# Kernel optimization log

Hardware: AMD Instinct MI355X
Metric: run time of the kernel (lower is better)

Reference implementation:

```python
import math
import jax
import jax.numpy as jnp
from jax import lax

D_MODEL = 1024
BATCH = 2
SEQ = 16384
DEPTH = 4

N_NSA_HEADS = 8
N_KV_HEADS = 2
GQA_GROUP = N_NSA_HEADS // N_KV_HEADS
HEAD_DIM = 64
NSA_WIDTH = N_NSA_HEADS * HEAD_DIM
KV_WIDTH = N_KV_HEADS * HEAD_DIM
N_BRANCHES = 3
N_GATES = N_BRANCHES * N_NSA_HEADS
CMP_BLOCK = 32
CMP_STRIDE = 16
CMP_HIDDEN = 4 * HEAD_DIM
SLC_BLOCK = 64
SLC_TOPK = 16
N_LOCAL_BLOCKS = 2
WINDOW = 512
Q_BLOCK = 128
GMLP_WIDTH = D_MODEL - NSA_WIDTH
N_GMLP_GROUPS = 8
GMLP_GROUP_DIM = GMLP_WIDTH // N_GMLP_GROUPS
GMLP_CHUNK = 128
IN_WIDTH = NSA_WIDTH + 6 * KV_WIDTH + N_GATES + 2 * GMLP_WIDTH
D_FF = ((8 * D_MODEL + 3 * 256 - 1) // (3 * 256)) * 256
N_BUCKETS = 32
REL_MAX_DISTANCE = 128
RMS_EPS = 1e-6
LN_EPS = 1e-5


def rms_norm(x, g):
    xf = x.astype(jnp.float32)
    y = xf * lax.rsqrt(jnp.mean(xf * xf, axis=-1, keepdims=True) + RMS_EPS)
    return (y * g.astype(jnp.float32)).astype(x.dtype)


def layer_norm(x, g, b):
    xf = x.astype(jnp.float32)
    mu = jnp.mean(xf, axis=-1, keepdims=True)
    var = jnp.mean(jnp.square(xf - mu), axis=-1, keepdims=True)
    y = (xf - mu) * lax.rsqrt(var + LN_EPS)
    return (y * g.astype(jnp.float32) + b.astype(jnp.float32)).astype(x.dtype)


def t5_bucket(dist):
    n = jnp.maximum(dist, 0)
    max_exact = N_BUCKETS // 2
    nf = jnp.maximum(n, max_exact).astype(jnp.float32)
    large = max_exact + (jnp.log(nf / max_exact) / math.log(REL_MAX_DISTANCE / max_exact)
                         * (N_BUCKETS - max_exact)).astype(jnp.int32)
    return jnp.where(n < max_exact, n, jnp.minimum(large, N_BUCKETS - 1))


def bias_shared(table, dist):
    b = table.astype(jnp.float32)[t5_bucket(dist)]
    return b.transpose(2, 0, 1).reshape(N_KV_HEADS, GQA_GROUP, *dist.shape)


def bias_grouped(table, dist):
    tab = table.astype(jnp.float32).reshape(N_BUCKETS, N_KV_HEADS, GQA_GROUP)
    b = jax.vmap(lambda t, d: t[d], in_axes=(1, 1), out_axes=1)(tab, t5_bucket(dist))
    return b.transpose(0, 1, 4, 2, 3)


def masked_softmax(logits, mask):
    lg = jnp.where(mask, logits.astype(jnp.float32), -jnp.inf)
    m = jnp.max(lg, axis=-1, keepdims=True)
    m = jnp.where(jnp.isfinite(m), m, 0.0)
    e = jnp.where(mask, jnp.exp(lg - m), 0.0)
    return e / jnp.maximum(jnp.sum(e, axis=-1, keepdims=True), 1e-30)


def compress_tokens(t, pos_emb, w1, w2):
    B, G, S, dh = t.shape
    r = CMP_BLOCK // CMP_STRIDE
    n_chunks = S // CMP_STRIDE
    n_cmp = n_chunks - r + 1
    chunks = t.reshape(B, G, n_chunks, CMP_STRIDE, dh)
    blocks = jnp.concatenate([chunks[:, :, i:i + n_cmp] for i in range(r)], axis=3)
    blocks = (blocks + pos_emb).reshape(B, G, n_cmp, CMP_BLOCK * dh)
    return jax.nn.gelu(blocks @ w1) @ w2


gather_blocks = jax.vmap(jax.vmap(lambda blocks, ix: blocks[ix]))


def nsa_gmlp_mixer(h, w_in, cmp_pos_k, cmp_w1_k, cmp_w2_k, cmp_pos_v, cmp_w1_v, cmp_w2_v,
                   gmlp_ln_g, gmlp_ln_b, gmlp_w_s, gmlp_b_s, w_out, rel_bias):
    B, S, _ = h.shape
    G, R, dh = N_KV_HEADS, GQA_GROUP, HEAD_DIM
    proj = jnp.einsum("bsd,de->bse", h, w_in)
    sizes = [NSA_WIDTH] + [KV_WIDTH] * 6 + [N_GATES, GMLP_WIDTH]
    points = [sum(sizes[:i + 1]) for i in range(len(sizes))]
    q, k_c, v_c, k_s, v_s, k_w, v_w, gate_logits, u, v = jnp.split(proj, points, axis=-1)

    def heads_kv(t):
        return t.reshape(B, S, G, dh).transpose(0, 2, 1, 3)

    q = q.reshape(B, S, G, R, dh).transpose(0, 2, 3, 1, 4) * (HEAD_DIM ** -0.5)
    gates = jax.nn.sigmoid(gate_logits.astype(jnp.float32)).reshape(B, S, G, R, N_BRANCHES)
    gates = gates.transpose(0, 2, 3, 1, 4)

    kc = compress_tokens(heads_kv(k_c), cmp_pos_k, cmp_w1_k, cmp_w2_k)
    vc = compress_tokens(heads_kv(v_c), cmp_pos_v, cmp_w1_v, cmp_w2_v)
    n_cmp = kc.shape[2]
    cmp_start = jnp.arange(n_cmp, dtype=jnp.int32) * CMP_STRIDE
    cmp_end = cmp_start + (CMP_BLOCK - 1)

    n_slc = S // SLC_BLOCK
    ks_blocks = heads_kv(k_s).reshape(B, G, n_slc, SLC_BLOCK, dh)
    vs_blocks = heads_kv(v_s).reshape(B, G, n_slc, SLC_BLOCK, dh)
    slc_start = jnp.arange(n_slc, dtype=jnp.int32) * SLC_BLOCK
    ov = (jnp.minimum(cmp_start[:, None] + CMP_BLOCK, slc_start[None, :] + SLC_BLOCK)
          - jnp.maximum(cmp_start[:, None], slc_start[None, :]))
    overlap = jnp.maximum(ov, 0).astype(jnp.float32) / CMP_BLOCK
    k_sel = min(SLC_TOPK, n_slc)

    pad = ((0, 0), (0, 0), (WINDOW, 0), (0, 0))
    kw_pad = jnp.pad(heads_kv(k_w), pad)
    vw_pad = jnp.pad(heads_kv(v_w), pad)

    def query_block(qi):
        s0 = qi * Q_BLOCK
        tq = s0 + jnp.arange(Q_BLOCK, dtype=jnp.int32)
        qb = lax.dynamic_slice_in_dim(q, s0, Q_BLOCK, axis=3)
        gb = lax.dynamic_slice_in_dim(gates, s0, Q_BLOCK, axis=3)

        d_c = tq[:, None] - cmp_end[None, :]
        lg_c = jnp.einsum("bgrqd,bgkd->bgrqk", qb, kc).astype(jnp.float32) + bias_shared(rel_bias, d_c)
        p_c = masked_softmax(lg_c, d_c >= 0)
        o_c = jnp.einsum("bgrqk,bgkd->bgrqd", p_c.astype(vc.dtype), vc)

        imp = jnp.einsum("bgrqk,kn->bgqn", p_c, overlap)
        jq = (tq // SLC_BLOCK)[:, None]
        blk = jnp.arange(n_slc, dtype=jnp.int32)[None, :]
        forced = (blk == 0) | ((blk <= jq) & (blk > jq - N_LOCAL_BLOCKS))
        score = jnp.where(forced, jnp.inf, jnp.where(blk <= jq, imp, -jnp.inf))
        _, idx = lax.top_k(score, k_sel)
        kb = gather_blocks(ks_blocks, idx).reshape(B, G, Q_BLOCK, k_sel * SLC_BLOCK, dh)
        vb = gather_blocks(vs_blocks, idx).reshape(B, G, Q_BLOCK, k_sel * SLC_BLOCK, dh)
        key_pos = (idx[..., None] * SLC_BLOCK + jnp.arange(SLC_BLOCK, dtype=jnp.int32)
                   ).reshape(B, G, Q_BLOCK, k_sel * SLC_BLOCK)
        d_s = tq[None, None, :, None] - key_pos
        lg_s = jnp.einsum("bgrqd,bgqkd->bgrqk", qb, kb).astype(jnp.float32) + bias_grouped(rel_bias, d_s)
        p_s = masked_softmax(lg_s, (d_s >= 0)[:, :, None])
        o_s = jnp.einsum("bgrqk,bgqkd->bgrqd", p_s.astype(vb.dtype), vb)

        kwb = lax.dynamic_slice_in_dim(kw_pad, s0, WINDOW + Q_BLOCK, axis=2)
        vwb = lax.dynamic_slice_in_dim(vw_pad, s0, WINDOW + Q_BLOCK, axis=2)
        kpos = s0 - WINDOW + jnp.arange(WINDOW + Q_BLOCK, dtype=jnp.int32)
        d_w = tq[:, None] - kpos[None, :]
        mask_w = (d_w >= 0) & (d_w < WINDOW) & (kpos[None, :] >= 0)
        lg_w = jnp.einsum("bgrqd,bgkd->bgrqk", qb, kwb).astype(jnp.float32) + bias_shared(rel_bias, d_w)
        p_w = masked_softmax(lg_w, mask_w)
        o_w = jnp.einsum("bgrqk,bgkd->bgrqd", p_w.astype(vwb.dtype), vwb)

        o = gb[..., 0:1] * o_c + gb[..., 1:2] * o_s + gb[..., 2:3] * o_w
        return o.astype(h.dtype)

    o = lax.map(query_block, jnp.arange(S // Q_BLOCK, dtype=jnp.int32))
    nsa_out = o.transpose(1, 0, 4, 2, 3, 5).reshape(B, S, NSA_WIDTH)

    z_u = jax.nn.gelu(u)
    z_v = layer_norm(jax.nn.gelu(v), gmlp_ln_g, gmlp_ln_b)
    n_chunks = S // GMLP_CHUNK
    zv = z_v.reshape(B, n_chunks, GMLP_CHUNK, N_GMLP_GROUPS, GMLP_GROUP_DIM)
    causal = jnp.tril(jnp.ones((GMLP_CHUNK, GMLP_CHUNK), dtype=bool))
    w_s = jnp.where(causal, gmlp_w_s, 0.0).astype(zv.dtype)
    sv = jnp.einsum("gts,bnsgd->bntgd", w_s, zv) + gmlp_b_s.T[None, None, :, :, None]
    gm = (z_u.reshape(B, n_chunks, GMLP_CHUNK, N_GMLP_GROUPS, GMLP_GROUP_DIM) * sv).reshape(B, S, GMLP_WIDTH)

    mixed = jnp.concatenate([nsa_out, gm.astype(h.dtype)], axis=-1)
    return jnp.einsum("bse,ed->bsd", mixed, w_out)


def swiglu_ffn(h, w_gate_up, w_down):
    gate, up = jnp.split(jnp.einsum("bsd,df->bsf", h, w_gate_up), 2, axis=-1)
    return jnp.einsum("bsf,fd->bsd", jax.nn.silu(gate) * up, w_down)


def setup_inputs(seed: int = 0) -> dict:
    key = jax.random.key(seed)
    ks = jax.random.split(key, 20)
    f32 = jnp.float32
    L = DEPTH

    def nrm(k, shape, scale):
        return jax.random.normal(k, shape, f32) * scale

    def gain(k, shape):
        return 1.0 + 0.05 * jax.random.normal(k, shape, f32)

    return {
        "x": nrm(ks[0], (BATCH, SEQ, D_MODEL), 1.0),
        "rel_bias": nrm(ks[1], (N_BUCKETS, N_NSA_HEADS), 0.5),
        "norm_mix_pre": gain(ks[2], (L, D_MODEL)),
        "norm_mix_post": gain(ks[3], (L, D_MODEL)),
        "norm_ffn_pre": gain(ks[4], (L, D_MODEL)),
        "norm_ffn_post": gain(ks[5], (L, D_MODEL)),
        "w_in": nrm(ks[6], (L, D_MODEL, IN_WIDTH), D_MODEL ** -0.5),
        "cmp_pos_k": nrm(ks[7], (L, CMP_BLOCK, HEAD_DIM), 0.1),
        "cmp_w1_k": nrm(ks[8], (L, CMP_BLOCK * HEAD_DIM, CMP_HIDDEN), (CMP_BLOCK * HEAD_DIM) ** -0.5),
        "cmp_w2_k": nrm(ks[9], (L, CMP_HIDDEN, HEAD_DIM), CMP_HIDDEN ** -0.5),
        "cmp_pos_v": nrm(ks[10], (L, CMP_BLOCK, HEAD_DIM), 0.1),
        "cmp_w1_v": nrm(ks[11], (L, CMP_BLOCK * HEAD_DIM, CMP_HIDDEN), (CMP_BLOCK * HEAD_DIM) ** -0.5),
        "cmp_w2_v": nrm(ks[12], (L, CMP_HIDDEN, HEAD_DIM), CMP_HIDDEN ** -0.5),
        "gmlp_ln_g": gain(ks[13], (L, GMLP_WIDTH)),
        "gmlp_ln_b": nrm(ks[14], (L, GMLP_WIDTH), 0.02),
        "gmlp_w_s": nrm(ks[15], (L, N_GMLP_GROUPS, GMLP_CHUNK, GMLP_CHUNK), GMLP_CHUNK ** -0.5),
        "gmlp_b_s": gain(ks[16], (L, N_GMLP_GROUPS, GMLP_CHUNK)),
        "w_out": nrm(ks[17], (L, D_MODEL, D_MODEL), D_MODEL ** -0.5),
        "w_gate_up": nrm(ks[18], (L, D_MODEL, 2 * D_FF), D_MODEL ** -0.5),
        "w_down": nrm(ks[19], (L, D_FF, D_MODEL), D_FF ** -0.5),
    }


def reference(x, rel_bias, norm_mix_pre, norm_mix_post, norm_ffn_pre, norm_ffn_post, w_in,
              cmp_pos_k, cmp_w1_k, cmp_w2_k, cmp_pos_v, cmp_w1_v, cmp_w2_v,
              gmlp_ln_g, gmlp_ln_b, gmlp_w_s, gmlp_b_s, w_out, w_gate_up, w_down):
    h = x
    for l in range(DEPTH):
        mix = nsa_gmlp_mixer(rms_norm(h, norm_mix_pre[l]), w_in[l],
                             cmp_pos_k[l], cmp_w1_k[l], cmp_w2_k[l],
                             cmp_pos_v[l], cmp_w1_v[l], cmp_w2_v[l],
                             gmlp_ln_g[l], gmlp_ln_b[l], gmlp_w_s[l], gmlp_b_s[l],
                             w_out[l], rel_bias)
        h = h + rms_norm(mix, norm_mix_post[l])
        ffn = swiglu_ffn(rms_norm(h, norm_ffn_pre[l]), w_gate_up[l], w_down[l])
        h = h + rms_norm(ffn, norm_ffn_post[l])
    return h
```

## Files before the change

### kernel.hip

```cpp
#include <hip/hip_runtime.h>
#include <hip/hip_cooperative_groups.h>
#include <cstdio>
#include <cstdint>
namespace cg = cooperative_groups;

#define LAS __attribute__((address_space(3)))
typedef unsigned short bf16_t;
typedef short bf16x8 __attribute__((ext_vector_type(8)));
typedef short s16x4 __attribute__((ext_vector_type(4)));
typedef float f32x2 __attribute__((ext_vector_type(2)));
typedef float f32x4 __attribute__((ext_vector_type(4)));
typedef float f32x16 __attribute__((ext_vector_type(16)));
typedef unsigned u32x2 __attribute__((ext_vector_type(2)));
typedef unsigned u32x4 __attribute__((ext_vector_type(4)));
typedef long l64x2 __attribute__((ext_vector_type(2)));

#ifndef REP_PA
#define REP_PA 1
#endif
#ifndef REP_PB
#define REP_PB 1
#endif
#ifndef REP_PC
#define REP_PC 1
#endif
#ifndef REP_PD
#define REP_PD 1
#endif
#ifndef REP_PF
#define REP_PF 1
#endif
#ifndef REP_PG
#define REP_PG 1
#endif
#ifndef SYNC_REP
#define SYNC_REP 1
#endif
#define GSYNC() do { for (int _r = 0; _r < SYNC_REP; ++_r) xcd_barrier((unsigned*)P_ws(p), (volatile LAS unsigned*)(lds + LDS_BYTES - 64)); } while (0)
#ifndef NSA_ENABLE
#define NSA_ENABLE 1
#endif

constexpr int NB = 2, S = 16384, DM = 1024, DEPTH = 4, MT = NB * S;
constexpr int INW = 2328, NINP = 2560, DFF = 2816, NGU = 2 * DFF;
constexpr int NCMP = 1024;
constexpr float RMS_EPS = 1e-6f, LN_EPS = 1e-5f;
constexpr float LOG2E = 1.4426950408889634f;
constexpr float QSCALE = 0.125f * LOG2E;
constexpr int NWAVES = 8, NTHREADS = 512;
constexpr int LDS_BYTES = 147456;

constexpr size_t MiB = 1u << 20;
constexpr size_t WS_W = 1 * MiB, W_LAYER = 26 * MiB;
constexpr size_t W_IN = 0, W_OUT = 5 * MiB, W_GU = 7 * MiB, W_DN = 18 * MiB, W_C1K = 23 * MiB + 512 * 1024, W_C1V = 24 * MiB + 512 * 1024,
                 W_C2K = 25 * MiB + 512 * 1024, W_C2V = W_C2K + 64 * 1024, W_CBK = W_C2V + 64 * 1024, W_CBV = W_CBK + 4096;
constexpr size_t WS_AN = 105 * MiB;
constexpr size_t WS_R1 = 169 * MiB;
constexpr size_t R_Q = 0, R_ZU = 32 * MiB, R_ZV = 64 * MiB, R_KC = 96 * MiB, R_VC = 105 * MiB, R_KS = 114 * MiB, R_VST = 122 * MiB, R_KW = 130 * MiB,
                 R_VWT = 138 * MiB, R_GATES = 146 * MiB, R_HID = 150 * MiB, R_KCMP = 154 * MiB, R_VCMPT = 155 * MiB;
constexpr size_t WS_MIX = 345 * MiB;
constexpr size_t WS_HB = WS_MIX + 64 * MiB;
constexpr size_t WS_RS = 256 * 1024;
constexpr size_t WS_END = 473 * MiB;

struct Params {
    const float* in[20];
    float* out;
    unsigned char* ws;
};

typedef const __attribute__((address_space(4))) unsigned char* kargp_t;
__device__ __forceinline__ void* karg_ld(int byte_off) {
    kargp_t k = (kargp_t)__builtin_amdgcn_kernarg_segment_ptr();
    int off = byte_off; asm volatile("" : "+s"(off));
    return *(void* const __attribute__((address_space(4)))*)(k + off);
}
__device__ __forceinline__ const float* P_in(const Params&, int i) { return (const float*)karg_ld(8 * i); }
__device__ __forceinline__ float* P_out(const Params&) { return (float*)karg_ld(160); }
__device__ __forceinline__ unsigned char* P_ws(const Params&) { return (unsigned char*)karg_ld(168); }
__device__ __forceinline__ unsigned cvt_pk_bf16(float lo, float hi) { unsigned r; asm volatile("v_cvt_pk_bf16_f32 %0, %1, %2" : "=v"(r) : "v"(lo), "v"(hi)); return r; }
__device__ __forceinline__ float fast_exp2(float x) { return __builtin_amdgcn_exp2f(x); }
__device__ __forceinline__ float fast_rcp(float x) { return __builtin_amdgcn_rcpf(x); }
__device__ __forceinline__ float gelu_tanh(float x) { const float u = x + 0.044715f * x * x * x; return x * fast_rcp(1.0f + fast_exp2(-2.3022081982f * u)); }
__device__ __forceinline__ float silu_f(float x) { return x * fast_rcp(1.0f + fast_exp2(-LOG2E * x)); }
__device__ __forceinline__ float sigmoid_f(float x) { return fast_rcp(1.0f + fast_exp2(-LOG2E * x)); }
__device__ __forceinline__ float wave_sum(float v) {
#pragma unroll
    for (int o = 1; o < 64; o <<= 1) v += __shfl_xor(v, o);
    return v;
}
__device__ __forceinline__ float wave_max(float v) {
#pragma unroll
    for (int o = 1; o < 64; o <<= 1) v = fmaxf(v, __shfl_xor(v, o));
    return v;
}
template <int CTRL> __device__ __forceinline__ float dpp_f(float x) { return __builtin_bit_cast(float, __builtin_amdgcn_mov_dpp(__builtin_bit_cast(int, x), CTRL, 0xf, 0xf, true)); }
__device__ __forceinline__ float xhalf_max(float x) { auto t = __builtin_amdgcn_permlane32_swap(__float_as_uint(x), __float_as_uint(x), false, false); return fmaxf(__uint_as_float(t[0]), __uint_as_float(t[1])); }
__device__ __forceinline__ float xhalf_sum(float x) { auto t = __builtin_amdgcn_permlane32_swap(__float_as_uint(x), __float_as_uint(x), false, false); return __uint_as_float(t[0]) + __uint_as_float(t[1]); }
__device__ __forceinline__ float quad_sum(float x) { x += dpp_f<0xB1>(x); x += dpp_f<0x4E>(x); return x; }
__device__ __forceinline__ float wave_max_fast(float x) {
    x = fmaxf(x, dpp_f<0xB1>(x)); x = fmaxf(x, dpp_f<0x4E>(x)); x = fmaxf(x, dpp_f<0x141>(x)); x = fmaxf(x, dpp_f<0x128>(x));
    auto s = __builtin_amdgcn_permlane16_swap(__float_as_uint(x), __float_as_uint(x), false, false); x = fmaxf(__uint_as_float(s[0]), __uint_as_float(s[1]));
    return xhalf_max(x);
// ... 91 lines not shown
        const int row0 = u.pm * BM + wr * 64 + fr;
#pragma unroll
        for (int bj = 0; bj < 2; ++bj) {
            const int col0 = bj * HALF + wc * 32 + 8 * fq;
            const f32x4 b0 = *(const f32x4*)(cbias + col0), b1 = *(const f32x4*)(cbias + col0 + 4);
#pragma unroll
            for (int ai = 0; ai < 2; ++ai)
#pragma unroll
                for (int m = 0; m < 4; ++m) {
                    const f32x4 v0 = acc[ai][bj][m][0] + b0, v1 = acc[ai][bj][m][1] + b1;
                    u32x4 w;
                    w.x = cvt_pk_bf16(gelu_tanh(v0[0]), gelu_tanh(v0[1])); w.y = cvt_pk_bf16(gelu_tanh(v0[2]), gelu_tanh(v0[3]));
                    w.z = cvt_pk_bf16(gelu_tanh(v1[0]), gelu_tanh(v1[1])); w.w = cvt_pk_bf16(gelu_tanh(v1[2]), gelu_tanh(v1[3]));
                    *(u32x4*)(hid + (size_t)(row0 + ai * HALF + m * 16) * 256 + col0) = w;
                }
        }
    }
};

struct EpiIn {
    static constexpr bool PERM = true;
    unsigned char* r1;
    const float* rs;
    __device__ __forceinline__ void operator()(const f32x4 (&acc)[2][2][4][2], const Unit& u, int wr, int wc, int fr, int fq) const {
        const int pn = u.pn;
        float rrv[2][4];
#pragma unroll
        for (int ai = 0; ai < 2; ++ai)
#pragma unroll
            for (int m = 0; m < 4; ++m) rrv[ai][m] = rs[u.pm * BM + ai * HALF + wr * 64 + m * 16 + fr];
#pragma unroll
        for (int ai = 0; ai < 2; ++ai)
#pragma unroll
            for (int m = 0; m < 4; ++m) {
                const int row = u.pm * BM + ai * HALF + wr * 64 + m * 16 + fr;
                const int b = row >> 14, s = row & (S - 1);
                const float rr = rrv[ai][m];
#pragma unroll
                for (int bj = 0; bj < 2; ++bj) {
                    f32x4 v0 = acc[ai][bj][m][0] * rr, v1 = acc[ai][bj][m][1] * rr;
                    const int cw = bj * HALF + wc * 32 + 8 * fq;
                    if (pn < 2) {
                        v0 = v0 * QSCALE; v1 = v1 * QSCALE;
                        u32x4 w; w.x = cvt_pk_bf16(v0[0], v0[1]); w.y = cvt_pk_bf16(v0[2], v0[3]); w.z = cvt_pk_bf16(v1[0], v1[1]); w.w = cvt_pk_bf16(v1[2], v1[3]);
                        *(u32x4*)((bf16_t*)(r1 + R_Q) + (size_t)row * 512 + pn * 256 + cw) = w;
                    } else if (pn < 5) {
                        const int g = wc >> 1, d = (wc & 1) * 32 + 8 * fq, bg = b * 2 + g;
                        if (pn == 2) {
                            bf16_t* base = (bf16_t*)(r1 + (bj == 0 ? R_KC : R_VC));
                            u32x4 w; w.x = cvt_pk_bf16(v0[0], v0[1]); w.y = cvt_pk_bf16(v0[2], v0[3]); w.z = cvt_pk_bf16(v1[0], v1[1]); w.w = cvt_pk_bf16(v1[2], v1[3]);
                            *(u32x4*)(base + ((size_t)bg * S + s) * 64 + d) = w;
                        } else if (pn == 3) {
                            if (bj == 0) {
                                int w0 = __builtin_amdgcn_cvt_pk_fp8_f32(v0[0], v0[1], 0, false); w0 = __builtin_amdgcn_cvt_pk_fp8_f32(v0[2], v0[3], w0, true);
                                int w1 = __builtin_amdgcn_cvt_pk_fp8_f32(v1[0], v1[1], 0, false); w1 = __builtin_amdgcn_cvt_pk_fp8_f32(v1[2], v1[3], w1, true);
                                u32x2 w; w.x = (unsigned)w0; w.y = (unsigned)w1;
                                *(u32x2*)(r1 + R_KS + (size_t)bg * S * 64 + (size_t)(s >> 6) * 4096 + ((s >> 4) & 3) * 1024 + (((d >> 3) & 3) * 16 + (s & 15)) * 16 + (d >> 5) * 8) = w;
                            } else {
                                const int kb = s & 63, kp = kb >> 5, k32 = kb & 31, fqv = (k32 >> 2) & 3, jj = ((k32 >> 4) << 2) | (k32 & 3);
                                unsigned char* dst = r1 + R_VST + (size_t)bg * S * 64 + (size_t)(s >> 6) * 4096 + (d >> 4) * 1024 + (fqv * 16 + (d & 15)) * 16 + kp * 8 + jj;
                                const int w0 = __builtin_amdgcn_cvt_pk_fp8_f32(v0[0], v0[1], 0, false), w1 = __builtin_amdgcn_cvt_pk_fp8_f32(v0[2], v0[3], 0, false);
                                const int w2 = __builtin_amdgcn_cvt_pk_fp8_f32(v1[0], v1[1], 0, false), w3 = __builtin_amdgcn_cvt_pk_fp8_f32(v1[2], v1[3], 0, false);
                                dst[0] = (unsigned char)(w0 & 0xff); dst[16] = (unsigned char)((w0 >> 8) & 0xff); dst[32] = (unsigned char)(w1 & 0xff); dst[48] = (unsigned char)((w1 >> 8) & 0xff);
                                dst[64] = (unsigned char)(w2 & 0xff); dst[80] = (unsigned char)((w2 >> 8) & 0xff); dst[96] = (unsigned char)(w3 & 0xff); dst[112] = (unsigned char)((w3 >> 8) & 0xff);
                            }
                        } else if (bj == 0) {
                            bf16_t* base = (bf16_t*)(r1 + R_KW);
                            u32x4 w; w.x = cvt_pk_bf16(v0[0], v0[1]); w.y = cvt_pk_bf16(v0[2], v0[3]); w.z = cvt_pk_bf16(v1[0], v1[1]); w.w = cvt_pk_bf16(v1[2], v1[3]);
                            *(u32x4*)(base + (size_t)bg * S * 64 + (size_t)(s >> 5) * 2048 + (d >> 4) * 512 + ((d >> 3) & 1) * 256 + (s & 31) * 8) = w;
                        } else {
                            const int kk = s & 31;
                            bf16_t* dst = (bf16_t*)(r1 + R_VWT) + (size_t)bg * S * 64 + (size_t)(s >> 5) * 2048 + (d >> 5) * 1024 + (kk >> 4) * 512 + ((kk >> 2) & 1) * 256 + (d & 31) * 8 + ((kk >> 3) & 1) * 4 + (kk & 3);
                            const unsigned w0 = cvt_pk_bf16(v0[0], v0[1]), w1 = cvt_pk_bf16(v0[2], v0[3]), w2 = cvt_pk_bf16(v1[0], v1[1]), w3 = cvt_pk_bf16(v1[2], v1[3]);
                            dst[0] = (bf16_t)(w0 & 0xffff); dst[8] = (bf16_t)(w0 >> 16); dst[16] = (bf16_t)(w1 & 0xffff); dst[24] = (bf16_t)(w1 >> 16);
                            dst[32] = (bf16_t)(w2 & 0xffff); dst[40] = (bf16_t)(w2 >> 16); dst[48] = (bf16_t)(w3 & 0xffff); dst[56] = (bf16_t)(w3 >> 16);
                        }
                    } else if (pn < 9) {
                        bf16_t* base = (bf16_t*)(r1 + ((pn < 7) ? R_ZU : R_ZV)); const int ct = (pn < 7) ? (pn - 5) : (pn - 7);
                        u32x4 w;
                        w.x = cvt_pk_bf16(gelu_tanh(v0[0]), gelu_tanh(v0[1])); w.y = cvt_pk_bf16(gelu_tanh(v0[2]), gelu_tanh(v0[3]));
                        w.z = cvt_pk_bf16(gelu_tanh(v1[0]), gelu_tanh(v1[1])); w.w = cvt_pk_bf16(gelu_tanh(v1[2]), gelu_tanh(v1[3]));
                        *(u32x4*)(base + (size_t)row * 512 + ct * 256 + cw) = w;
                    } else {
                        if (bj == 0 && wc == 0 && fq < 3) {
                            float* gp = (float*)(r1 + R_GATES) + (size_t)row * 24 + 8 * fq;
                            *(f32x4*)gp = (f32x4){sigmoid_f(v0[0]), sigmoid_f(v0[1]), sigmoid_f(v0[2]), sigmoid_f(v0[3])};
                            *(f32x4*)(gp + 4) = (f32x4){sigmoid_f(v1[0]), sigmoid_f(v1[1]), sigmoid_f(v1[2]), sigmoid_f(v1[3])};
                        }
                    }
                }
            }
    }
};

template <class Epi>
__device__ __forceinline__ void gemm_phase(LAS unsigned char* lds, const Gemm g, const StaticOrder& S, const Epi& E) {
    int tid = threadIdx.x; LAUNDER(tid);
    const int wid = __builtin_amdgcn_readfirstlane(tid >> 6), lane = tid & 63, wr = wid >> 2, wc = wid & 3, fr = lane & 15, fq = lane >> 4;
    const int K = g.K, nt = K / BK, lda = g.lda;
    unsigned voffA[2], voffB[2];
#pragma unroll
    for (int i = 0; i < 2; ++i) { int R, C; stage_rc(tid * 16 + i * 8192, R, C); const int Rb = Epi::PERM ? ((R & ~31) + perm32(R & 31)) : R;
        voffA[i] = (unsigned)(R * lda + C) * 2u; voffB[i] = (unsigned)(Rb * K + C) * 2u; }
    const size_t kstep = (size_t)(BK * 2);
    const size_t hA = (size_t)HALF * lda * 2, hB = (size_t)HALF * K * 2;
    const size_t tA = 2 * hA, tB = 2 * hB;
// ... 220 lines not shown
            float wv[8] = {w0[0], w0[1], w0[2], w0[3], w1[0], w1[1], w1[2], w1[3]};
#pragma unroll
            for (int e = 0; e < 8; ++e) wv[e] = (s0 + e <= t) ? wv[e] : 0.f;
            u32x4 wb; wb.x = cvt_pk_bf16(wv[0], wv[1]); wb.y = cvt_pk_bf16(wv[2], wv[3]); wb.z = cvt_pk_bf16(wv[4], wv[5]); wb.w = cvt_pk_bf16(wv[6], wv[7]);
            const bf16x8 bfrag = __builtin_bit_cast(bf16x8, wb);
            const bf16x8 a0 = *(const LAS bf16x8*)(zt + (r) * ZPITCH + s0);
            const bf16x8 a1 = *(const LAS bf16x8*)(zt + (32 + r) * ZPITCH + s0);
            acc0 = MFMA32(a0, bfrag, acc0);
            acc1 = MFMA32(a1, bfrag, acc1);
        }
        const float bs = b_s[t];
        const size_t rowoff = (size_t)(tok0 + t) * 512 + wave * 64;
        bf16_t* mrow = mixed + (size_t)(tok0 + t) * 1024 + 512 + wave * 64;
#pragma unroll
        for (int dt = 0; dt < 2; ++dt)
#pragma unroll
            for (int i4 = 0; i4 < 4; ++i4) {
                const int d = 32 * dt + 8 * i4 + 4 * h;
                const u32x2 zz = *(const u32x2*)(zu + rowoff + d);
                const float z0 = __uint_as_float(zz.x << 16), z1 = __uint_as_float(zz.x & 0xffff0000u), z2 = __uint_as_float(zz.y << 16), z3 = __uint_as_float(zz.y & 0xffff0000u);
                const f32x16& a = dt ? acc1 : acc0;
                u32x2 o; o.x = cvt_pk_bf16(z0 * (a[4 * i4] + bs), z1 * (a[4 * i4 + 1] + bs)); o.y = cvt_pk_bf16(z2 * (a[4 * i4 + 2] + bs), z3 * (a[4 * i4 + 3] + bs));
                *(u32x2*)(mrow + d) = o;
            }
    }
}

__device__ __forceinline__ void cmp_gemm2(const bf16_t* hidden, const bf16_t* w2t, bf16_t* kcmp, bf16_t* vcmpT, int kv, int row0, int lane) {
    LAUNDER(lane);
    const int r = lane & 31, h = lane >> 5;
    f32x16 acc[2];
#pragma unroll
    for (int i = 0; i < 16; ++i) { acc[0][i] = 0.f; acc[1][i] = 0.f; }
#pragma unroll
    for (int ks = 0; ks < 16; ++ks) {
        const bf16x8 hf = *(const bf16x8*)(hidden + (size_t)(row0 + r) * 256 + ks * 16 + h * 8);
#pragma unroll
        for (int dt = 0; dt < 2; ++dt) {
            const bf16x8 wf = *(const bf16x8*)(w2t + (size_t)(dt * 32 + r) * 256 + ks * 16 + h * 8);
            if (kv == 0) acc[dt] = MFMA32(wf, hf, acc[dt]);
            else         acc[dt] = MFMA32(hf, wf, acc[dt]);
        }
    }
#pragma unroll
    for (int dt = 0; dt < 2; ++dt)
#pragma unroll
        for (int i4 = 0; i4 < 4; ++i4) {
            u32x2 o; o.x = cvt_pk_bf16(acc[dt][4 * i4], acc[dt][4 * i4 + 1]); o.y = cvt_pk_bf16(acc[dt][4 * i4 + 2], acc[dt][4 * i4 + 3]);
            if (kv == 0) *(u32x2*)(kcmp + (size_t)(row0 >> 5) * 2048 + (dt * 2 + (i4 >> 1)) * 512 + (i4 & 1) * 256 + r * 8 + 4 * h) = o;
            else         *(u32x2*)(vcmpT + (size_t)(row0 >> 5) * 2048 + dt * 1024 + (i4 >> 1) * 512 + h * 256 + r * 8 + (i4 & 1) * 4) = o;
        }
}

constexpr int NSA_WAVE_LDS = 11264;
constexpr float NEG_INF = -__builtin_inff();

__device__ __forceinline__ void load_k(bf16x8 (&kf)[4], const bf16_t* Kt, int lane) {
    const int r = lane & 31, h = lane >> 5;
#pragma unroll
    for (int ks = 0; ks < 4; ++ks) kf[ks] = *(const bf16x8*)(Kt + ks * 512 + lane * 8);
}
__device__ __forceinline__ void load_v(bf16x8 (&vf)[2][2], const bf16_t* vT, int lane) {
    const int r = lane & 31, h = lane >> 5;
#pragma unroll
    for (int dt = 0; dt < 2; ++dt)
#pragma unroll
        for (int s = 0; s < 2; ++s) vf[dt][s] = *(const bf16x8*)(vT + dt * 1024 + s * 512 + lane * 8);
}
__device__ __forceinline__ f32x16 qk_tile(const bf16x8 (&kf)[4], const bf16x8 (&qf)[4]) {
    f32x16 s;
#pragma unroll
    for (int i = 0; i < 16; ++i) s[i] = 0.f;
#pragma unroll
    for (int ks = 0; ks < 4; ++ks) s = MFMA32(kf[ks], qf[ks], s);
    return s;
}
template <int STRIDE> __device__ __forceinline__ void score_tile(f32x16& s, int dl, int dmax, bool lane_ok, bool fast, float lutfar, const LAS float* lutr) {
    if (fast) {
#pragma unroll
        for (int i = 0; i < 16; ++i) s[i] = lane_ok ? (s[i] + lutfar) : NEG_INF;
    } else {
#pragma unroll
        for (int i = 0; i < 16; ++i) {
            const int d = dl - STRIDE * ((i & 3) + 8 * (i >> 2));
            const bool ok = lane_ok && d >= 0 && d < dmax;
            const int di = min(max(d, 0), 128);
            s[i] = ok ? (s[i] + lutr[di]) : NEG_INF;
        }
    }
}
__device__ __forceinline__ void pv_tile(f32x16& o0, f32x16& o1, const f32x16& pr, const bf16x8 (&vf)[2][2]) {
#pragma unroll
    for (int s = 0; s < 2; ++s) {
        u32x4 pk; pk.x = cvt_pk_bf16(pr[8 * s], pr[8 * s + 1]); pk.y = cvt_pk_bf16(pr[8 * s + 2], pr[8 * s + 3]); pk.z = cvt_pk_bf16(pr[8 * s + 4], pr[8 * s + 5]); pk.w = cvt_pk_bf16(pr[8 * s + 6], pr[8 * s + 7]);
        const bf16x8 pb = __builtin_bit_cast(bf16x8, pk);
        o0 = MFMA32(vf[0][s], pb, o0);
        o1 = MFMA32(vf[1][s], pb, o1);
    }
}
template <bool FAST> __device__ __forceinline__ void online_step(f32x16& s, float bias, bool lane_ok, float& m, float& l, f32x16& o0, f32x16& o1, const bf16x8 (&vf)[2][2]) {
    float mx = fmaxf(fmaxf(fmaxf(s[0], s[1]), fmaxf(s[2], s[3])), fmaxf(fmaxf(s[4], s[5]), fmaxf(s[6], s[7])));
    mx = fmaxf(mx, fmaxf(fmaxf(fmaxf(s[8], s[9]), fmaxf(s[10], s[11])), fmaxf(fmaxf(s[12], s[13]), fmaxf(s[14], s[15]))));
    if (FAST) { mx += bias; mx = lane_ok ? mx : NEG_INF; }
    mx = xhalf_max(mx);
    if (__any(mx > m + 8.0f)) {
        const float mnew = (mx > m + 8.0f) ? mx : m;
        const float alpha = fast_exp2(m - mnew);
// ... 156 lines not shown
#pragma unroll
            for (int ks = 0; ks < 4; ++ks) kf[ks] = kn[ks];
            if (T + 1 < ntile) load_k(kn, kcmp + (size_t)(T + 1) * 2048, lane);
            f32x16 s = qk_tile(kf, qf);
            const int base = 512 * T + 31;
            const bool fast = (tq0 - base - 16 * 31) >= 128;
            score_tile<16>(s, tq - base - 64 * h, 1 << 30, true, fast, lutfar, lutr);
            float mx = s[0];
#pragma unroll
            for (int i = 1; i < 16; ++i) mx = fmaxf(mx, s[i]);
            mx = xhalf_max(mx);
            const float mnew = fmaxf(m, mx);
            float ps = 0.f;
#pragma unroll
            for (int i = 0; i < 16; ++i) ps += fast_exp2(s[i] - mnew);
            ps = xhalf_sum(ps);
            l = l * fast_exp2(m - mnew) + ps; m = mnew;
        }
        const float c2 = (l > 0.f) ? (m + __builtin_amdgcn_logf(l)) : __builtin_inff();
        const float c2f = c2 - lutfar;
        f32x16 o0, o1;
#pragma unroll
        for (int i = 0; i < 16; ++i) { o0[i] = 0.f; o1[i] = 0.f; }
        if (ntile > 0) load_k(kn, kcmp, lane);
        for (int T = 0; T < ntile; ++T) {
#pragma unroll
            for (int ks = 0; ks < 4; ++ks) kf[ks] = kn[ks];
            load_v(vf, vcmpT + (size_t)T * 2048, lane);
            if (T + 1 < ntile) load_k(kn, kcmp + (size_t)(T + 1) * 2048, lane);
            f32x16 s = qk_tile(kf, qf);
            const int base = 512 * T + 31;
            const bool fast = (tq0 - base - 16 * 31) >= 128;
            if (fast) {
#pragma unroll
                for (int i = 0; i < 16; ++i) s[i] = fast_exp2(s[i] - c2f);
            } else {
                score_tile<16>(s, tq - base - 64 * h, 1 << 30, true, false, lutfar, lutr);
#pragma unroll
                for (int i = 0; i < 16; ++i) s[i] = fast_exp2(s[i] - c2);
            }
#pragma unroll
            for (int i4 = 0; i4 < 4; ++i4) {
                float a = (s[4 * i4] + s[4 * i4 + 1]) + (s[4 * i4 + 2] + 0.5f * s[4 * i4 + 3]);
                float bb = 0.5f * s[4 * i4 + 3];
                a = quad_sum(a); bb = quad_sum(bb);
                if (r == i4) {
                    const int n = 8 * T + 2 * i4 + h;
                    atomicAdd((float*)(imp + ql * 256 + n), a);
                    if (n + 1 < 256) atomicAdd((float*)(imp + ql * 256 + n + 1), bb);
                }
            }
            pv_tile(o0, o1, s, vf);
        }
#pragma unroll
        for (int i = 0; i < 16; ++i) { oa0[i] = g0 * o0[i]; oa1[i] = g0 * o1[i]; }
    }
    asm volatile("s_waitcnt lgkmcnt(0)" ::: "memory");
    __builtin_amdgcn_wave_barrier();
    if (jq >= 3) {
        float val[8][4];
#pragma unroll
        for (int qq = 0; qq < 8; ++qq) {
            const f32x4 iv = *(const LAS f32x4*)(imp + qq * 256 + 4 * lane);
#pragma unroll
            for (int e = 0; e < 4; ++e) { const int n = 4 * lane + e; val[qq][e] = (n >= 1 && n <= jq - 2) ? iv[e] : -1.0f; }
        }
        unsigned mybits[8];
#pragma unroll
        for (int qq = 0; qq < 8; ++qq) mybits[qq] = 0u;
        for (int round = 0; round < 13; ++round) {
#pragma unroll
            for (int qq = 0; qq < 8; ++qq) {
                const float lb = fmaxf(fmaxf(val[qq][0], val[qq][1]), fmaxf(val[qq][2], val[qq][3]));
                const float wm = wave_max_fast(lb);
                const unsigned long long bal = __ballot(lb == wm);
                const int wl = __builtin_ctzll(bal | (1ull << 63));
                const bool win = (lane == wl) && (wm >= 0.f);
                const int e = (val[qq][0] == wm) ? 0 : ((val[qq][1] == wm) ? 1 : ((val[qq][2] == wm) ? 2 : 3));
                mybits[qq] |= win ? (1u << e) : 0u;
                val[qq][0] = (win && e == 0) ? -2.0f : val[qq][0]; val[qq][1] = (win && e == 1) ? -2.0f : val[qq][1];
                val[qq][2] = (win && e == 2) ? -2.0f : val[qq][2]; val[qq][3] = (win && e == 3) ? -2.0f : val[qq][3];
            }
        }
#pragma unroll
        for (int qq = 0; qq < 8; ++qq)
            if (mybits[qq]) atomicOr((unsigned*)(selw + qq * 8 + (lane >> 3)), mybits[qq] << ((lane & 7) * 4));
    }
    asm volatile("s_waitcnt lgkmcnt(0)" ::: "memory");
    __builtin_amdgcn_wave_barrier();
    {
        unsigned uwA = 0u, uwB = 0u;
        if (lane < 8) {
#pragma unroll
            for (int qq = 0; qq < 4; ++qq) { uwA |= selw[qq * 8 + lane]; uwB |= selw[(qq + 4) * 8 + lane]; }
        }
        int cntA = 0, cntB = 0;
        for (int k = 0; k < 8; ++k) {
            unsigned bits = (unsigned)__builtin_amdgcn_readlane((int)uwA, k);
            while (bits) { const int bit = __builtin_ctz(bits); bits &= bits - 1u; if (lane == 0) list[cntA] = 32 * k + bit; ++cntA; }
            bits = (unsigned)__builtin_amdgcn_readlane((int)uwB, k);
            while (bits) { const int bit = __builtin_ctz(bits); bits &= bits - 1u; if (lane == 0) list[64 + cntB] = 32 * k + bit; ++cntB; }
        }
        asm volatile("s_waitcnt lgkmcnt(0)" ::: "memory");
        __builtin_amdgcn_wave_barrier();
        LAS float* ostage = imp;
        const int c16 = lane & 15, fq = lane >> 4, q4 = c16 >> 2, r16 = c16 & 3;
        const LAS float* lutr16 = lut + r16 * 132;
        const float lutfar16 = lutr16[128];
        for (int grp = 0; grp < 2; ++grp) {
            const int cnt = grp ? cntB : cntA, lbase = grp * 64;
            const int tqg = tq0 + 4 * grp + q4, tq0g = tq0 + 4 * grp;
            long q8[2];
            {
                const bf16_t* qp = qb + ((size_t)b * S + tqg) * 512 + (g * 4 + r16) * 64 + 8 * fq;
#pragma unroll
                for (int ks = 0; ks < 2; ++ks) {
                    const bf16x8 qv = *(const bf16x8*)(qp + 32 * ks);
                    float f[8];
#pragma unroll
                    for (int e = 0; e < 8; ++e) f[e] = bf2f((bf16_t)qv[e]) * (1.0f / QSCALE);
                    q8[ks] = pack_fp8x8(f[0], f[1], f[2], f[3], f[4], f[5], f[6], f[7]);
                }
            }
            float m = -1e30f;
            f32x4 lacc = (f32x4){0.f, 0.f, 0.f, 0.f};
            const long ones8 = 0x3838383838383838L;
            f32x4 o[4];
#pragma unroll
            for (int dt = 0; dt < 4; ++dt) o[dt] = (f32x4){0.f, 0.f, 0.f, 0.f};
            const int npair = (cnt + 1) >> 1;
            if (lane == 0 && (cnt & 1)) list[lbase + cnt] = 0;
            asm volatile("s_waitcnt lgkmcnt(0)" ::: "memory");
            __builtin_amdgcn_wave_barrier();
            long k8[2][8], v8[2][8];
            int n0 = __builtin_amdgcn_readfirstlane(list[lbase]), n1 = __builtin_amdgcn_readfirstlane(list[lbase + 1]);
#pragma unroll
            for (int i = 0; i < 4; ++i) { const l64x2 t0 = *(const l64x2*)(ks8 + (size_t)n0 * 4096 + i * 1024 + lane * 16), t1 = *(const l64x2*)(ks8 + (size_t)n1 * 4096 + i * 1024 + lane * 16);
                k8[0][2 * i] = t0[0]; k8[0][2 * i + 1] = t0[1]; k8[1][2 * i] = t1[0]; k8[1][2 * i + 1] = t1[1]; }
            for (int it = 0; it < npair; ++it) {
                const int nb[2] = {n0, n1};
                const bool real1 = (2 * it + 1) < cnt;
#pragma unroll
                for (int u = 0; u < 2; ++u)
#pragma unroll
                    for (int i = 0; i < 4; ++i) { const l64x2 t = *(const l64x2*)(vs8 + (size_t)nb[u] * 4096 + i * 1024 + lane * 16); v8[u][2 * i] = t[0]; v8[u][2 * i + 1] = t[1]; }
                f32x4 sc[2][4];
#pragma unroll
                for (int u = 0; u < 2; ++u)
#pragma unroll
                    for (int kt = 0; kt < 4; ++kt) {
                        sc[u][kt] = __builtin_amdgcn_mfma_f32_16x16x32_fp8_fp8(k8[u][2 * kt], q8[0], (f32x4){0.f, 0.f, 0.f, 0.f}, 0, 0, 0);
                        sc[u][kt] = __builtin_amdgcn_mfma_f32_16x16x32_fp8_fp8(k8[u][2 * kt + 1], q8[1], sc[u][kt], 0, 0, 0);
                    }
                if (it + 1 < npair) {
                    n0 = __builtin_amdgcn_readfirstlane(list[lbase + 2 * it + 2]); n1 = __builtin_amdgcn_readfirstlane(list[lbase + 2 * it + 3]);
#pragma unroll
                    for (int i = 0; i < 4; ++i) { const l64x2 t0 = *(const l64x2*)(ks8 + (size_t)n0 * 4096 + i * 1024 + lane * 16), t1 = *(const l64x2*)(ks8 + (size_t)n1 * 4096 + i * 1024 + lane * 16);
                        k8[0][2 * i] = t0[0]; k8[0][2 * i + 1] = t0[1]; k8[1][2 * i] = t1[0]; k8[1][2 * i + 1] = t1[1]; }
                }
                bool ok[2];
                ok[0] = (selw[(grp * 4 + q4) * 8 + (nb[0] >> 5)] >> (nb[0] & 31)) & 1u;
                ok[1] = real1 && ((selw[(grp * 4 + q4) * 8 + (nb[1] >> 5)] >> (nb[1] & 31)) & 1u);
                const int bmax = real1 ? max(nb[0], nb[1]) : nb[0];
                const bool fast = (tq0g - 64 * bmax - 63) >= 128;
                float mx = NEG_INF;
                if (fast) {
#pragma unroll
                    for (int u = 0; u < 2; ++u) {
                        float t = fmaxf(fmaxf(fmaxf(sc[u][0][0], sc[u][0][1]), fmaxf(sc[u][0][2], sc[u][0][3])), fmaxf(fmaxf(sc[u][1][0], sc[u][1][1]), fmaxf(sc[u][1][2], sc[u][1][3])));
                        t = fmaxf(t, fmaxf(fmaxf(fmaxf(sc[u][2][0], sc[u][2][1]), fmaxf(sc[u][2][2], sc[u][2][3])), fmaxf(fmaxf(sc[u][3][0], sc[u][3][1]), fmaxf(sc[u][3][2], sc[u][3][3]))));
                        mx = fmaxf(mx, ok[u] ? (t * QSCALE + lutfar16) : NEG_INF);
                    }
                } else {
#pragma unroll
                    for (int u = 0; u < 2; ++u)
#pragma unroll
                        for (int kt = 0; kt < 4; ++kt)
#pragma unroll
                            for (int e = 0; e < 4; ++e) {
                                const int d = tqg - 64 * nb[u] - 16 * kt - 4 * fq - e;
                                const bool okk = ok[u] && d >= 0;
                                const float v = okk ? (sc[u][kt][e] * QSCALE + lutr16[min(max(d, 0), 128)]) : NEG_INF;
                                sc[u][kt][e] = v; mx = fmaxf(mx, v);
                            }
                }
                {
                    auto t1 = __builtin_amdgcn_permlane16_swap(__float_as_uint(mx), __float_as_uint(mx), false, false); mx = fmaxf(__uint_as_float(t1[0]), __uint_as_float(t1[1]));
                    mx = xhalf_max(mx);
                }
                if (__any(mx > m + 2.0f)) {
                    const float mnew = (mx > m + 2.0f) ? mx : m;
                    const float alpha = fast_exp2(m - mnew);
                    lacc = lacc * alpha; m = mnew;
#pragma unroll
                    for (int dt = 0; dt < 4; ++dt) o[dt] = o[dt] * alpha;
                }
                if (fast) {
#pragma unroll
                    for (int u = 0; u < 2; ++u) {
                        const float cexp = ok[u] ? (m - lutfar16 - 6.0f) : __builtin_inff();
#pragma unroll
                        for (int kt = 0; kt < 4; ++kt)
#pragma unroll
                            for (int e = 0; e < 4; ++e) sc[u][kt][e] = fast_exp2(__builtin_fmaf(sc[u][kt][e], QSCALE, -cexp));
                    }
                } else {
                    const float cexp = m - 6.0f;
#pragma unroll
                    for (int u = 0; u < 2; ++u)
#pragma unroll
                        for (int kt = 0; kt < 4; ++kt)
#pragma unroll
                            for (int e = 0; e < 4; ++e) sc[u][kt][e] = fast_exp2(sc[u][kt][e] - cexp);
                }
#pragma unroll
                for (int u = 0; u < 2; ++u) {
                    const long pb0 = pack_fp8x8(sc[u][0][0], sc[u][0][1], sc[u][0][2], sc[u][0][3], sc[u][1][0], sc[u][1][1], sc[u][1][2], sc[u][1][3]);
                    const long pb1 = pack_fp8x8(sc[u][2][0], sc[u][2][1], sc[u][2][2], sc[u][2][3], sc[u][3][0], sc[u][3][1], sc[u][3][2], sc[u][3][3]);
#pragma unroll
                    for (int dt = 0; dt < 4; ++dt) {
                        o[dt] = __builtin_amdgcn_mfma_f32_16x16x32_fp8_fp8(v8[u][2 * dt], pb0, o[dt], 0, 0, 0);
                        o[dt] = __builtin_amdgcn_mfma_f32_16x16x32_fp8_fp8(v8[u][2 * dt + 1], pb1, o[dt], 0, 0, 0);
                    }
                    lacc = __builtin_amdgcn_mfma_f32_16x16x32_fp8_fp8(ones8, pb0, lacc, 0, 0, 0);
                    lacc = __builtin_amdgcn_mfma_f32_16x16x32_fp8_fp8(ones8, pb1, lacc, 0, 0, 0);
                }
            }
            const float l = lacc[0];
            const float invl = (l > 0.f) ? 1.0f / l : 0.f;
#pragma unroll
            for (int dt = 0; dt < 4; ++dt) *(LAS f32x4*)(ostage + ((grp * 4 + q4) * 4 + r16) * 64 + 16 * dt + 4 * fq) = o[dt] * invl;
        }
        asm volatile("s_waitcnt lgkmcnt(0)" ::: "memory");
        __builtin_amdgcn_wave_barrier();
#pragma unroll
        for (int dt = 0; dt < 2; ++dt)
#pragma unroll
            for (int i4 = 0; i4 < 4; ++i4) {
                const f32x4 v = *(const LAS f32x4*)(ostage + (ql * 4 + r) * 64 + 32 * dt + 8 * i4 + 4 * h);
                if (dt == 0) { oa0[4 * i4] += g1 * v[0]; oa0[4 * i4 + 1] += g1 * v[1]; oa0[4 * i4 + 2] += g1 * v[2]; oa0[4 * i4 + 3] += g1 * v[3]; }
                else         { oa1[4 * i4] += g1 * v[0]; oa1[4 * i4 + 1] += g1 * v[1]; oa1[4 * i4 + 2] += g1 * v[2]; oa1[4 * i4 + 3] += g1 * v[3]; }
            }
        asm volatile("s_waitcnt lgkmcnt(0)" ::: "memory");
        __builtin_amdgcn_wave_barrier();
    }
    {
        {
            const bf16_t* qp = qb + tok * 512 + (g * 4 + r) * 64 + h * 8;
            asm volatile("" : "+v"(qp));
#pragma unroll
            for (int ks = 0; ks < 4; ++ks) qf[ks] = *(const bf16x8*)(qp + ks * 16);
        }
        const int T0 = max(0, (tq0 - 511) >> 5), T1 = (tq0 + 7) >> 5;
        float m = -1e30f, l = 0.f;
        f32x16 o0, o1;
#pragma unroll
        for (int i = 0; i < 16; ++i) { o0[i] = 0.f; o1[i] = 0.f; }
        load_k(kn, kwb + (size_t)(32 * T0) * 64, lane);
        for (int T = T0; T <= T1; ++T) {
#pragma unroll
            for (int ks = 0; ks < 4; ++ks) kf[ks] = kn[ks];
            load_v(vf, vwT + (size_t)T * 2048, lane);
            if (T < T1) load_k(kn, kwb + (size_t)(32 * (T + 1)) * 64, lane);
            const int base = 32 * T;
            f32x16 s = qk_tile(kf, qf);
            if (((tq0 - base - 31) >= 128) && ((tq0 + 7 - base) < 512)) online_step<true>(s, lutfar, true, m, l, o0, o1, vf);
            else { score_tile<1>(s, tq - base - 4 * h, 512, true, false, lutfar, lutr); online_step<false>(s, 0.f, true, m, l, o0, o1, vf); }
        }
        const float sc = (l > 0.f) ? g2 / l : 0.f;
#pragma unroll
        for (int i = 0; i < 16; ++i) { oa0[i] += sc * o0[i]; oa1[i] += sc * o1[i]; }
    }
    bf16_t* orow = mixed + tok * 1024 + (g * 4 + r) * 64;
#pragma unroll
    for (int dt = 0; dt < 2; ++dt)
#pragma unroll
        for (int i4 = 0; i4 < 4; ++i4) {
            const f32x16& a = dt ? oa1 : oa0;
            u32x2 o; o.x = cvt_pk_bf16(a[4 * i4], a[4 * i4 + 1]); o.y = cvt_pk_bf16(a[4 * i4 + 2], a[4 * i4 + 3]);
            *(u32x2*)(orow + 32 * dt + 8 * i4 + 4 * h) = o;
        }
}


#define XB_TMO      128
#define XB_XCNT(j)  (256  + 64 * (j))
#define XB_XSUB(j)  (1280 + 64 * (j))
// ... 240 lines not shown
```

Before: 6.194 ms.

## Fold softmax scale into fp8 Q/K and park branch accumulators in LDS

Rescales the fp8 selected-branch K by 0.25 and Q by 4 so the MFMA output is already in log2 units, and seeds the MFMA accumulator with the softmax offset so the far-block exp path skips per-element fmas. Reorders the fast path so the max reduction and rescale happen on the biased scores. It also spills the compressed-branch output accumulators (oa0/oa1) to a per-wave LDS region during the selected-branch loop to cut register pressure, growing LDS per block. The risks are fp8 range and precision changes from the new scaling, and lower occupancy from the larger LDS footprint.

```diff
diff --git a/kernel.hip b/kernel.hip
--- a/kernel.hip
+++ b/kernel.hip
@@ -48,7 +48,7 @@
 constexpr float LOG2E = 1.4426950408889634f;
 constexpr float QSCALE = 0.125f * LOG2E;
 constexpr int NWAVES = 8, NTHREADS = 512;
-constexpr int LDS_BYTES = 147456;
+constexpr int LDS_BYTES = 156672;
 
 constexpr size_t MiB = 1u << 20;
 constexpr size_t WS_W = 1 * MiB, W_LAYER = 26 * MiB;
@@ -246,6 +246,7 @@
                             *(u32x4*)(base + ((size_t)bg * S + s) * 64 + d) = w;
                         } else if (pn == 3) {
                             if (bj == 0) {
+                                v0 = v0 * 0.25f; v1 = v1 * 0.25f;
                                 int w0 = __builtin_amdgcn_cvt_pk_fp8_f32(v0[0], v0[1], 0, false); w0 = __builtin_amdgcn_cvt_pk_fp8_f32(v0[2], v0[3], w0, true);
                                 int w1 = __builtin_amdgcn_cvt_pk_fp8_f32(v1[0], v1[1], 0, false); w1 = __builtin_amdgcn_cvt_pk_fp8_f32(v1[2], v1[3], w1, true);
                                 u32x2 w; w.x = (unsigned)w0; w.y = (unsigned)w1;
@@ -572,7 +573,7 @@
         }
 }
 
-constexpr int NSA_WAVE_LDS = 11264;
+constexpr int NSA_WAVE_LDS = 19456;
 constexpr float NEG_INF = -__builtin_inff();
 
 __device__ __forceinline__ void load_k(bf16x8 (&kf)[4], const bf16_t* Kt, int lane) {
@@ -835,8 +836,11 @@
             }
             pv_tile(o0, o1, s, vf);
         }
-#pragma unroll
-        for (int i = 0; i < 16; ++i) { oa0[i] = g0 * o0[i]; oa1[i] = g0 * o1[i]; }
+        {
+            LAS float* park = (LAS float*)(lds + wave * NSA_WAVE_LDS + 11264);
+#pragma unroll
+            for (int i = 0; i < 16; ++i) { park[i * 64 + lane] = g0 * o0[i]; park[(16 + i) * 64 + lane] = g0 * o1[i]; }
+        }
     }
     asm volatile("s_waitcnt lgkmcnt(0)" ::: "memory");
     __builtin_amdgcn_wave_barrier();
@@ -901,7 +905,7 @@
                     const bf16x8 qv = *(const bf16x8*)(qp + 32 * ks);
                     float f[8];
 #pragma unroll
-                    for (int e = 0; e < 8; ++e) f[e] = bf2f((bf16_t)qv[e]) * (1.0f / QSCALE);
+                    for (int e = 0; e < 8; ++e) f[e] = bf2f((bf16_t)qv[e]) * 4.0f;
                     q8[ks] = pack_fp8x8(f[0], f[1], f[2], f[3], f[4], f[5], f[6], f[7]);
                 }
             }
@@ -927,34 +931,61 @@
                 for (int u = 0; u < 2; ++u)
 #pragma unroll
                     for (int i = 0; i < 4; ++i) { const l64x2 t = *(const l64x2*)(vs8 + (size_t)nb[u] * 4096 + i * 1024 + lane * 16); v8[u][2 * i] = t[0]; v8[u][2 * i + 1] = t[1]; }
-                f32x4 sc[2][4];
-#pragma unroll
-                for (int u = 0; u < 2; ++u)
-#pragma unroll
-                    for (int kt = 0; kt < 4; ++kt) {
-                        sc[u][kt] = __builtin_amdgcn_mfma_f32_16x16x32_fp8_fp8(k8[u][2 * kt], q8[0], (f32x4){0.f, 0.f, 0.f, 0.f}, 0, 0, 0);
-                        sc[u][kt] = __builtin_amdgcn_mfma_f32_16x16x32_fp8_fp8(k8[u][2 * kt + 1], q8[1], sc[u][kt], 0, 0, 0);
-                    }
-                if (it + 1 < npair) {
-                    n0 = __builtin_amdgcn_readfirstlane(list[lbase + 2 * it + 2]); n1 = __builtin_amdgcn_readfirstlane(list[lbase + 2 * it + 3]);
-#pragma unroll
-                    for (int i = 0; i < 4; ++i) { const l64x2 t0 = *(const l64x2*)(ks8 + (size_t)n0 * 4096 + i * 1024 + lane * 16), t1 = *(const l64x2*)(ks8 + (size_t)n1 * 4096 + i * 1024 + lane * 16);
-                        k8[0][2 * i] = t0[0]; k8[0][2 * i + 1] = t0[1]; k8[1][2 * i] = t1[0]; k8[1][2 * i + 1] = t1[1]; }
-                }
                 bool ok[2];
                 ok[0] = (selw[(grp * 4 + q4) * 8 + (nb[0] >> 5)] >> (nb[0] & 31)) & 1u;
                 ok[1] = real1 && ((selw[(grp * 4 + q4) * 8 + (nb[1] >> 5)] >> (nb[1] & 31)) & 1u);
                 const int bmax = real1 ? max(nb[0], nb[1]) : nb[0];
                 const bool fast = (tq0g - 64 * bmax - 63) >= 128;
-                float mx = NEG_INF;
+                const bool fresh = m < -1e29f;
+                const float mref = fresh ? 0.f : m;
+                float ini[2];
+                ini[0] = fast ? (ok[0] ? -(mref - lutfar16 - 6.0f) : NEG_INF) : 0.f;
+                ini[1] = fast ? (ok[1] ? -(mref - lutfar16 - 6.0f) : NEG_INF) : 0.f;
+                f32x4 sc[2][4];
+#pragma unroll
+                for (int u = 0; u < 2; ++u)
+#pragma unroll
+                    for (int kt = 0; kt < 4; ++kt) {
+                        sc[u][kt] = __builtin_amdgcn_mfma_f32_16x16x32_fp8_fp8(k8[u][2 * kt], q8[0], (f32x4){ini[u], ini[u], ini[u], ini[u]}, 0, 0, 0);
+                        sc[u][kt] = __builtin_amdgcn_mfma_f32_16x16x32_fp8_fp8(k8[u][2 * kt + 1], q8[1], sc[u][kt], 0, 0, 0);
+                    }
+                if (it + 1 < npair) {
+                    n0 = __builtin_amdgcn_readfirstlane(list[lbase + 2 * it + 2]); n1 = __builtin_amdgcn_readfirstlane(list[lbase + 2 * it + 3]);
+#pragma unroll
+                    for (int i = 0; i < 4; ++i) { const l64x2 t0 = *(const l64x2*)(ks8 + (size_t)n0 * 4096 + i * 1024 + lane * 16), t1 = *(const l64x2*)(ks8 + (size_t)n1 * 4096 + i * 1024 + lane * 16);
+                        k8[0][2 * i] = t0[0]; k8[0][2 * i + 1] = t0[1]; k8[1][2 * i] = t1[0]; k8[1][2 * i + 1] = t1[1]; }
+                }
                 if (fast) {
+                    float t = NEG_INF;
 #pragma unroll
                     for (int u = 0; u < 2; ++u) {
-                        float t = fmaxf(fmaxf(fmaxf(sc[u][0][0], sc[u][0][1]), fmaxf(sc[u][0][2], sc[u][0][3])), fmaxf(fmaxf(sc[u][1][0], sc[u][1][1]), fmaxf(sc[u][1][2], sc[u][1][3])));
-                        t = fmaxf(t, fmaxf(fmaxf(fmaxf(sc[u][2][0], sc[u][2][1]), fmaxf(sc[u][2][2], sc[u][2][3])), fmaxf(fmaxf(sc[u][3][0], sc[u][3][1]), fmaxf(sc[u][3][2], sc[u][3][3]))));
-                        mx = fmaxf(mx, ok[u] ? (t * QSCALE + lutfar16) : NEG_INF);
+                        float tt = fmaxf(fmaxf(fmaxf(sc[u][0][0], sc[u][0][1]), fmaxf(sc[u][0][2], sc[u][0][3])), fmaxf(fmaxf(sc[u][1][0], sc[u][1][1]), fmaxf(sc[u][1][2], sc[u][1][3])));
+                        tt = fmaxf(tt, fmaxf(fmaxf(fmaxf(sc[u][2][0], sc[u][2][1]), fmaxf(sc[u][2][2], sc[u][2][3])), fmaxf(fmaxf(sc[u][3][0], sc[u][3][1]), fmaxf(sc[u][3][2], sc[u][3][3]))));
+                        t = fmaxf(t, tt);
                     }
+                    { auto t1 = __builtin_amdgcn_permlane16_swap(__float_as_uint(t), __float_as_uint(t), false, false); t = fmaxf(__uint_as_float(t1[0]), __uint_as_float(t1[1])); t = xhalf_max(t); }
+                    const float mxt = t - 6.0f + mref;
+                    const bool need = fresh ? (t > NEG_INF) : (mxt > m + 2.0f);
+                    if (__any(need)) {
+                        const float mnew = need ? mxt : m;
+                        const float delta = need ? (mnew - mref) : 0.f;
+                        const float alpha = (need && !fresh) ? fast_exp2(m - mnew) : 1.0f;
+                        lacc = lacc * alpha; m = mnew;
+#pragma unroll
+                        for (int dt = 0; dt < 4; ++dt) o[dt] = o[dt] * alpha;
+#pragma unroll
+                        for (int u = 0; u < 2; ++u)
+#pragma unroll
+                            for (int kt = 0; kt < 4; ++kt) sc[u][kt] = sc[u][kt] - delta;
+                    }
+#pragma unroll
+                    for (int u = 0; u < 2; ++u)
+#pragma unroll
+                        for (int kt = 0; kt < 4; ++kt)
+#pragma unroll
+                            for (int e = 0; e < 4; ++e) sc[u][kt][e] = fast_exp2(sc[u][kt][e]);
                 } else {
+                    float mx = NEG_INF;
 #pragma unroll
                     for (int u = 0; u < 2; ++u)
 #pragma unroll
@@ -963,31 +994,17 @@
                             for (int e = 0; e < 4; ++e) {
                                 const int d = tqg - 64 * nb[u] - 16 * kt - 4 * fq - e;
                                 const bool okk = ok[u] && d >= 0;
-                                const float v = okk ? (sc[u][kt][e] * QSCALE + lutr16[min(max(d, 0), 128)]) : NEG_INF;
+                                const float v = okk ? (sc[u][kt][e] + lutr16[min(max(d, 0), 128)]) : NEG_INF;
                                 sc[u][kt][e] = v; mx = fmaxf(mx, v);
                             }
-                }
-                {
-                    auto t1 = __builtin_amdgcn_permlane16_swap(__float_as_uint(mx), __float_as_uint(mx), false, false); mx = fmaxf(__uint_as_float(t1[0]), __uint_as_float(t1[1]));
-                    mx = xhalf_max(mx);
-                }
-                if (__any(mx > m + 2.0f)) {
-                    const float mnew = (mx > m + 2.0f) ? mx : m;
-                    const float alpha = fast_exp2(m - mnew);
-                    lacc = lacc * alpha; m = mnew;
-#pragma unroll
-                    for (int dt = 0; dt < 4; ++dt) o[dt] = o[dt] * alpha;
-                }
-                if (fast) {
-#pragma unroll
-                    for (int u = 0; u < 2; ++u) {
-                        const float cexp = ok[u] ? (m - lutfar16 - 6.0f) : __builtin_inff();
-#pragma unroll
-                        for (int kt = 0; kt < 4; ++kt)
-#pragma unroll
-                            for (int e = 0; e < 4; ++e) sc[u][kt][e] = fast_exp2(__builtin_fmaf(sc[u][kt][e], QSCALE, -cexp));
+                    { auto t1 = __builtin_amdgcn_permlane16_swap(__float_as_uint(mx), __float_as_uint(mx), false, false); mx = fmaxf(__uint_as_float(t1[0]), __uint_as_float(t1[1])); mx = xhalf_max(mx); }
+                    if (__any(mx > m + 2.0f)) {
+                        const float mnew = (mx > m + 2.0f) ? mx : m;
+                        const float alpha = fast_exp2(m - mnew);
+                        lacc = lacc * alpha; m = mnew;
+#pragma unroll
+                        for (int dt = 0; dt < 4; ++dt) o[dt] = o[dt] * alpha;
                     }
-                } else {
                     const float cexp = m - 6.0f;
 #pragma unroll
                     for (int u = 0; u < 2; ++u)
@@ -1016,6 +1033,11 @@
         }
         asm volatile("s_waitcnt lgkmcnt(0)" ::: "memory");
         __builtin_amdgcn_wave_barrier();
+        {
+            const LAS float* park = (const LAS float*)(lds + wave * NSA_WAVE_LDS + 11264);
+#pragma unroll
+            for (int i = 0; i < 16; ++i) { oa0[i] = park[i * 64 + lane]; oa1[i] = park[(16 + i) * 64 + lane]; }
+        }
 #pragma unroll
         for (int dt = 0; dt < 2; ++dt)
 #pragma unroll
```

After: 6.168 ms. About the same (-0.4%).
